# Kernel optimization log

Hardware: AMD Instinct MI355X
Metric: run time of the kernel (lower is better)

Reference implementation:

```python
import jax, jax.numpy as jnp
from jax import lax
import numpy as np

D_MODEL = 2048
BATCH = 4
SEQ = 2048
DEPTH = 2

GRID_W = 64
CTX_LEN = 256
LRU_WIDTH = 1024
LRU_BLOCKS = 8
LRU_BLOCK_W = LRU_WIDTH // LRU_BLOCKS
LRU_C = 8.0
CONV_W = 4
MLA_HEADS = 8
MLA_Q_RANK = 512
MLA_KV_RANK = 256
MLA_NOPE = 128
MLA_ROPE = 64
MLA_V = 128
MLA_SCALE = (MLA_NOPE + MLA_ROPE) ** -0.5
SWA_HEADS = 16
SWA_KV_HEADS = 4
SWA_HEAD_DIM = 64
SWA_REP = SWA_HEADS // SWA_KV_HEADS
SWA_SCALE = SWA_HEAD_DIM ** -0.5
WINDOW = 128
BLOCK = 128
N_BRANCH = 3
BRANCH_W = 1024
MIX_COLS = (LRU_WIDTH, LRU_WIDTH, MLA_Q_RANK, MLA_KV_RANK, MLA_ROPE,
            SWA_HEADS * SWA_HEAD_DIM, SWA_KV_HEADS * SWA_HEAD_DIM, SWA_KV_HEADS * SWA_HEAD_DIM)
MIX_IN = 4416
IN_COLS = MIX_IN + N_BRANCH * D_MODEL
FFN_HIDDEN = -(-8 * D_MODEL // (3 * 256)) * 256
ROPE_BASE = 10000.0
LN_EPS = 1e-5
RMS_EPS = 1e-6


F32 = jnp.float32


def _layer_norm(x, g, b):
    xf = x.astype(F32)
    mu = jnp.mean(xf, -1, keepdims=True)
    var = jnp.mean(jnp.square(xf - mu), -1, keepdims=True)
    return ((xf - mu) * lax.rsqrt(var + LN_EPS) * g.astype(F32) + b.astype(F32)).astype(x.dtype)


def _rms_norm(x, g):
    xf = x.astype(F32)
    return (xf * lax.rsqrt(jnp.mean(xf * xf, -1, keepdims=True) + RMS_EPS) * g.astype(F32)).astype(x.dtype)


def _axial_angles(rows, rot_dim):
    row = jnp.repeat(jnp.arange(rows, dtype=F32), GRID_W)
    col = jnp.tile(jnp.arange(GRID_W, dtype=F32), rows)
    half = rot_dim // 2
    inv = ROPE_BASE ** (-jnp.arange(0, half, 2, dtype=F32) / half)
    return row[:, None] * inv, col[:, None] * inv


def _rope_1d(x, ang):
    f = ang.shape[-1]
    cos = jnp.cos(ang)[None, :, None, :]
    sin = jnp.sin(ang)[None, :, None, :]
    x1 = x[..., :f].astype(F32)
    x2 = x[..., f:].astype(F32)
    return jnp.concatenate([x1 * cos - x2 * sin, x1 * sin + x2 * cos], -1).astype(x.dtype)


def _axial_rope(x, ang_row, ang_col):
    half = x.shape[-1] // 2
    return jnp.concatenate([_rope_1d(x[..., :half], ang_row), _rope_1d(x[..., half:], ang_col)], -1)


def _centred_dwconv(x, w, b):
    t = x.shape[1]
    left = CONV_W // 2
    xp = jnp.pad(x, ((0, 0), (left, CONV_W - 1 - left), (0, 0)))
    out = xp[:, 0:t] * w[0]
    for k in range(1, CONV_W):
        out = out + xp[:, k:k + t] * w[k]
    return out + b


def _blockdiag(x, w, b):
    xb = x.reshape(x.shape[:-1] + (LRU_BLOCKS, LRU_BLOCK_W))
    return (jnp.einsum('btnj,njk->btnk', xb, w) + b).reshape(x.shape)


def _lru_coeffs(x, wr, br, wi, bi, lam):
    r = jax.nn.sigmoid(_blockdiag(x, wr, br).astype(F32))
    i = jax.nn.sigmoid(_blockdiag(x, wi, bi).astype(F32))
    log_a = -LRU_C * r * jax.nn.softplus(-lam.astype(F32))
    a = jnp.exp(log_a)
    mult = jnp.sqrt(-jnp.expm1(2.0 * log_a))
    return a, mult * i * x.astype(F32)


def _lin_combine(left, right):
    a_l, b_l = left
    a_r, b_r = right
    return a_l * a_r, a_r * b_l + b_r


def _linear_scan(a, b, h0):
    b = b.at[:, 0].add(a[:, 0] * h0)
    return lax.associative_scan(_lin_combine, (a, b), axis=1)[1]


def _rglru(xl, xc, lp):
    xl = _centred_dwconv(xl, lp['conv_w'], lp['conv_b'])
    xc = _centred_dwconv(xc, lp['conv_w'], lp['conv_b'])
    h0 = jnp.zeros((xl.shape[0], xl.shape[2]), F32)
    rev = lambda t: jnp.flip(t, axis=1)
    hs_l, hs_c = [], []
    for d in range(2):
        prm = (lp['lru_wr'][d], lp['lru_br'][d], lp['lru_wi'][d], lp['lru_bi'][d], lp['lru_lambda'][d])
        a_c, b_c = _lru_coeffs(xc, *prm)
        a_l, b_l = _lru_coeffs(xl, *prm)
        if d == 1:
            a_c, b_c, a_l, b_l = rev(a_c), rev(b_c), rev(a_l), rev(b_l)
        s_c = _linear_scan(a_c, b_c, h0)
        s_l = _linear_scan(a_l, b_l, s_c[:, -1])
        if d == 1:
            s_c, s_l = rev(s_c), rev(s_l)
        hs_l.append(s_l)
        hs_c.append(s_c)
    return hs_l[0] + hs_l[1], hs_c[0] + hs_c[1]


def _mla_q(q_lin, lp, ang):
    bsz, t, _ = q_lin.shape
    q = (_rms_norm(q_lin, lp['mla_q_norm']) @ lp['mla_w_q_up']).reshape(bsz, t, MLA_HEADS, MLA_NOPE + MLA_ROPE)
    q_nope, q_rope = q[..., :MLA_NOPE], q[..., MLA_NOPE:]
    if ang is not None:
        q_rope = _axial_rope(q_rope, *ang)
    return jnp.concatenate([q_nope, q_rope], -1)


def _mla_kv(kv_lin, kr_lin, lp, ang):
    bsz, t, _ = kv_lin.shape
    kv = (_rms_norm(kv_lin, lp['mla_kv_norm']) @ lp['mla_w_kv_up']).reshape(bsz, t, MLA_HEADS, MLA_NOPE + MLA_V)
    k_nope, v = kv[..., :MLA_NOPE], kv[..., MLA_NOPE:]
    k_rope = kr_lin[:, :, None, :]
    if ang is not None:
        k_rope = _axial_rope(k_rope, *ang)
    k = jnp.concatenate([k_nope, jnp.broadcast_to(k_rope, (bsz, t, MLA_HEADS, MLA_ROPE))], -1)
    return k, v


def _softmax_attend(q, k, v, scale):
    s = jnp.einsum('bqhd,bkhd->bhqk', q, k).astype(F32) * scale
    p = jax.nn.softmax(s, axis=-1).astype(v.dtype)
    return jnp.einsum('bhqk,bkhd->bqhd', p, v)


def _blocked_attend(q, k, v, scale):
    bsz, t, h, dk = q.shape
    nb = t // BLOCK
    qb = jnp.moveaxis(q.reshape(bsz, nb, BLOCK, h, dk), 1, 0)
    out = lax.map(lambda qi: _softmax_attend(qi, k, v, scale), qb)
    return jnp.moveaxis(out, 0, 1).reshape(bsz, t, h * v.shape[-1])


def _swa_latent(q, k, v, kc, vc, sinks):
    bsz, s, _, d = q.shape
    g, r, nb = SWA_KV_HEADS, SWA_REP, s // BLOCK
    qb = q.reshape(bsz, nb, BLOCK, g, r, d)

    def band(t):
        tp = jnp.pad(t, ((0, 0), (BLOCK, BLOCK), (0, 0), (0, 0))).reshape(bsz, nb + 2, BLOCK, g, d)
        return jnp.concatenate([tp[:, :-2], tp[:, 1:-1], tp[:, 2:]], axis=2)

    kb, vb = band(k), band(v)
    s_band = jnp.einsum('bnqgrd,bnkgd->bgrnqk', qb, kb).astype(F32) * SWA_SCALE
    qpos = jnp.arange(nb)[:, None, None] * BLOCK + jnp.arange(BLOCK)[None, :, None]
    kpos = jnp.arange(nb)[:, None, None] * BLOCK - BLOCK + jnp.arange(3 * BLOCK)[None, None, :]
    valid = (jnp.abs(kpos - qpos) <= WINDOW) & (kpos >= 0) & (kpos < s)
    s_band = jnp.where(valid, s_band, -jnp.inf)
    s_ctx = jnp.einsum('bnqgrd,bcgd->bgrnqc', qb, kc).astype(F32) * SWA_SCALE
    sink = jnp.broadcast_to(sinks.astype(F32).reshape(g, r)[None, :, :, None, None, None], s_ctx.shape[:-1] + (1,))
    p = jax.nn.softmax(jnp.concatenate([sink, s_ctx, s_band], -1), axis=-1)
    n_ctx = kc.shape[1]
    p_ctx = p[..., 1:1 + n_ctx].astype(v.dtype)
    p_band = p[..., 1 + n_ctx:].astype(v.dtype)
    out = (jnp.einsum('bgrnqc,bcgd->bnqgrd', p_ctx, vc)
           + jnp.einsum('bgrnqk,bnkgd->bnqgrd', p_band, vb))
    return out.reshape(bsz, s, SWA_HEADS * d)


def _swa_context(qc, kc, vc, sinks):
    bsz, n_ctx, _, d = qc.shape
    g, r = SWA_KV_HEADS, SWA_REP
    qg = qc.reshape(bsz, n_ctx, g, r, d)
    s = jnp.einsum('bqgrd,bkgd->bgrqk', qg, kc).astype(F32) * SWA_SCALE
    sink = jnp.broadcast_to(sinks.astype(F32).reshape(g, r)[None, :, :, None, None], s.shape[:-1] + (1,))
    p = jax.nn.softmax(jnp.concatenate([sink, s], -1), axis=-1)[..., 1:].astype(vc.dtype)
    return jnp.einsum('bgrqk,bkgd->bqgrd', p, vc).reshape(bsz, n_ctx, SWA_HEADS * d)


def _merge(gate_lin, ys, w_branch, w_out):
    yst = jnp.stack(ys, axis=2)
    z = jnp.einsum('btnw,nwd->btnd', yst, w_branch)
    gates = jax.nn.sigmoid(gate_lin.reshape(z.shape).astype(F32)).astype(z.dtype)
    return jnp.sum(gates * z, axis=2) @ w_out


def _mixer(u, uc, ang_mla, ang_swa, lp, need_ctx):
    bsz, s, _ = u.shape
    n_ctx = uc.shape[1]
    g, d = SWA_KV_HEADS, SWA_HEAD_DIM
    split_at = np.cumsum(MIX_COLS)[:-1].tolist()
    proj = u @ lp['w_in']
    projc = uc @ lp['w_in'][:, :MIX_IN]
    a_x, a_g, b_q, b_kv, b_kr, c_q, c_k, c_v = jnp.split(proj[..., :MIX_IN], split_at, axis=-1)
    a_xc, a_gc, b_qc, b_kvc, b_krc, c_qc, c_kc, c_vc = jnp.split(projc, split_at, axis=-1)

    h_l, h_c = _rglru(a_x, a_xc, lp)
    y_a = (h_l * jax.nn.gelu(a_g.astype(F32))).astype(u.dtype)

    k_b, v_b = _mla_kv(b_kv, b_kr, lp, ang_mla)
    kc_b, vc_b = _mla_kv(b_kvc, b_krc, lp, None)
    q_b = _mla_q(b_q, lp, ang_mla)
    y_b = _blocked_attend(q_b, jnp.concatenate([kc_b, k_b], 1), jnp.concatenate([vc_b, v_b], 1), MLA_SCALE)

    q_c = _axial_rope(c_q.reshape(bsz, s, SWA_HEADS, d), *ang_swa)
    k_c = _axial_rope(c_k.reshape(bsz, s, g, d), *ang_swa)
    v_c = c_v.reshape(bsz, s, g, d)
    kc_c = c_kc.reshape(bsz, n_ctx, g, d)
    vc_c = c_vc.reshape(bsz, n_ctx, g, d)
    y_c = _swa_latent(q_c, k_c, v_c, kc_c, vc_c, lp['swa_sinks'])

    y = _merge(proj[..., MIX_IN:], (y_a, y_b.astype(u.dtype), y_c.astype(u.dtype)), lp['w_branch'], lp['w_out'])
    if not need_ctx:
        return y, None
    yc_a = (h_c * jax.nn.gelu(a_gc.astype(F32))).astype(uc.dtype)
    qc_b = _mla_q(b_qc, lp, None)
    yc_b = _softmax_attend(qc_b, kc_b, vc_b, MLA_SCALE).reshape(bsz, n_ctx, MLA_HEADS * MLA_V)
    yc_c = _swa_context(c_qc.reshape(bsz, n_ctx, SWA_HEADS, d), kc_c, vc_c, lp['swa_sinks'])
    yc = _merge(uc @ lp['w_in'][:, MIX_IN:], (yc_a, yc_b.astype(uc.dtype), yc_c.astype(uc.dtype)),
                lp['w_branch'], lp['w_out'])
    return y, yc


def _swiglu(u, w_in, w_out):
    gt, up = jnp.split(u @ w_in, 2, axis=-1)
    return (jax.nn.silu(gt) * up) @ w_out


def setup_inputs(seed: int = 0) -> dict:
    key = jax.random.key(seed)
    ks = iter(jax.random.split(key, 32))
# ... rest of the reference not shown
```

## Files before the change

kernel.hip:

```cpp
#include <hip/hip_runtime.h>
#include <hip/hip_cooperative_groups.h>
#include <cstdio>
#include <cstdint>
namespace cg = cooperative_groups;

#define LAS __attribute__((address_space(3)))
typedef unsigned short bf16_t;
typedef short bf16x8 __attribute__((ext_vector_type(8)));
typedef float f32x4 __attribute__((ext_vector_type(4)));
typedef float f32x2 __attribute__((ext_vector_type(2)));
typedef unsigned u32x4 __attribute__((ext_vector_type(4)));
typedef unsigned u32x2 __attribute__((ext_vector_type(2)));

constexpr int DM = 2048, NBATCH = 4, SEQ = 2048, CTXL = 256;
constexpr int CR = NBATCH * CTXL;
constexpr int MR = CR + NBATCH * SEQ;
constexpr int INC = 10560, LDP = 10752;
constexpr int FF = 5632;
constexpr int NTH = 512;
constexpr float ALPHA = 1.41421356237f;
constexpr float LOG2E = 1.44269504089f;

constexpr size_t SZ_WIN = (size_t)LDP * 2048 * 2, SZ_WQ = (size_t)1536 * 512 * 2, SZ_WK = (size_t)1024 * 256 * 2, SZ_WV = SZ_WK;
constexpr size_t SZ_WLRU = (size_t)2 * 2 * 8 * 128 * 128 * 2, SZ_WBR = (size_t)3 * 2048 * 1024 * 2, SZ_WOUT = (size_t)2048 * 2048 * 2;
constexpr size_t SZ_WF1 = (size_t)11264 * 2048 * 2, SZ_WF2 = (size_t)2048 * 5632 * 2;
constexpr size_t OW_IN = 0, OW_Q = OW_IN + SZ_WIN, OW_K = OW_Q + SZ_WQ, OW_V = OW_K + SZ_WK, OW_LRU = OW_V + SZ_WV, OW_BR = OW_LRU + SZ_WLRU,
                 OW_OUT = OW_BR + SZ_WBR, OW_F1 = OW_OUT + SZ_WOUT, OW_F2 = OW_F1 + SZ_WF1, W_LAYER = OW_F2 + SZ_WF2;
constexpr size_t WS_PROJ = 2 * W_LAYER;
constexpr size_t WS_XV = WS_PROJ + (size_t)MR * LDP * 2;
constexpr size_t WS_U = WS_XV + (size_t)MR * 2048 * 4;
constexpr size_t WS_Y = WS_U + (size_t)MR * 2048 * 2;
constexpr size_t WS_QB = WS_Y + (size_t)MR * 3072 * 2;
constexpr size_t WS_KN = WS_QB + (size_t)MR * 1536 * 2;
constexpr size_t WS_VT = WS_KN + (size_t)MR * 1024 * 2;
constexpr size_t WS_SVT = WS_VT + (size_t)MR * 1024 * 2;
constexpr size_t WS_MB = WS_SVT + (size_t)MR * 256 * 2;
constexpr size_t WS_ADA = WS_MB + (size_t)MR * 2048 * 2;
constexpr size_t WS_RMS = WS_ADA + (size_t)2 * 5 * 12288 * 4;
constexpr size_t WS_SUM = WS_RMS + (size_t)MR * 12 * 4;
constexpr size_t WS_ROPE = WS_SUM + (size_t)2 * 144 * 1024 * 8;
constexpr size_t WS_BAR = WS_ROPE + 64 * 16 * 8;
constexpr size_t WS_END = WS_BAR + 16384;

constexpr int LDS_BYTES = 131072 + 64;

struct Args { const float* in[27]; float* out; unsigned char* ws; int ph_lo, ph_hi; };

__device__ __forceinline__ unsigned cvt_pk_bf16(float lo, float hi) { unsigned r; asm volatile("v_cvt_pk_bf16_f32 %0, %1, %2" : "=v"(r) : "v"(lo), "v"(hi)); return r; }
__device__ __forceinline__ float bflo(unsigned w) { return __uint_as_float(w << 16); }
__device__ __forceinline__ float bfhi(unsigned w) { return __uint_as_float(w & 0xffff0000u); }
__device__ __forceinline__ float bf2f(bf16_t v) { return __uint_as_float((unsigned)v << 16); }
__device__ __forceinline__ float sigmoidf_(float x) { return 1.0f / (1.0f + __expf(-x)); }
__device__ __forceinline__ float wave_sum(float v) {
#pragma unroll
    for (int o = 32; o >= 1; o >>= 1) v += __shfl_xor(v, o);
    return v;
}
__device__ __forceinline__ float xmax16(float x) { const unsigned u = __float_as_uint(x); auto r = __builtin_amdgcn_permlane16_swap(u, u, false, false); return fmaxf(__uint_as_float(r[0]), __uint_as_float(r[1])); }
__device__ __forceinline__ float xmax32(float x) { const unsigned u = __float_as_uint(x); auto r = __builtin_amdgcn_permlane32_swap(u, u, false, false); return fmaxf(__uint_as_float(r[0]), __uint_as_float(r[1])); }
__device__ __forceinline__ int opaque_tid() { int t = threadIdx.x; asm volatile("" : "+v"(t)); return t; }
__device__ __forceinline__ int ada_row(int R) { return R < CR ? 4 : (R - CR) >> 11; }

namespace pg8 {
constexpr int BM = 256, BK = 64, HALF = 128, HTB = HALF * BK * 2, STAGE_BYTES = 8 * HTB;
__device__ __forceinline__ int lds_byte(int r, int c) { const int st = (r >> 4) * 2 + (c >> 5), rr = r & 15, cc = c & 31, ob = rr * 64 + cc * 2; return st * 1024 + (ob ^ (((ob >> 9) & 1) << 5)); }
__device__ __forceinline__ void stage_rc(int b, int& R, int& C) { const int st = b / 1024, sb = b % 1024, swz = sb ^ (((sb >> 9) & 1) << 5); R = (st >> 1) * 16 + swz / 64; C = (st & 1) * 32 + (swz % 64) / 2; }
__device__ __forceinline__ int perm32(int rho) { const int n = rho >> 4, i = rho & 15; return 8 * (i >> 2) + 4 * n + (i & 3); }

struct Unit { int pm, pn, z; };
struct Gemm { const bf16_t* A; const bf16_t* Bt; int lda, ldb, K; long zA, zB; };

struct Order {
    int nM, nN, pm0, pn0, nwg;
    __device__ __forceinline__ void init(int nM_, int nN_, int pm0_, int pn0_) { nM = nM_; nN = nN_; pm0 = pm0_; pn0 = pn0_; nwg = nM_ * nN_; }
    __device__ __forceinline__ void map(int L, Unit& u) const {
        int wgid = L; { const int q = nwg / 8, r = nwg % 8, xcd = wgid % 8, off = wgid / 8; wgid = (xcd < r ? xcd * (q + 1) : r * (q + 1) + (xcd - r) * q) + off; }
        const int nig = 8 * nN, gid = wgid / nig, fm = gid * 8, gsz = (nM - fm) < 8 ? (nM - fm) : 8;
        u.pm = pm0 + fm + ((wgid % nig) % gsz); u.pn = pn0 + (wgid % nig) / gsz;
    }
};
template <int ZREP, bool ZSPREAD = false> struct Sched {
    Order a, b; int G, c;
    __device__ __forceinline__ bool next(int i, Unit& u) const {
        if (ZSPREAD) { const int L = i * G + c; if (L >= a.nwg * ZREP) return false; const int t = L / ZREP; u.z = L - t * ZREP; a.map(t, u); return true; }
        const int rnd = i / ZREP; u.z = i - rnd * ZREP; int L = rnd * G + c;
        if (L < a.nwg) { a.map(L, u); return true; }
        L -= a.nwg; if (L < b.nwg) { b.map(L, u); return true; }
        return false;
    }
};

template <class Epi, class SchedT>
__device__ __forceinline__ void gemm_phase(LAS unsigned char* lds, const Gemm g, const SchedT& S, const Epi& E) {
    const int tid = opaque_tid(), wid = __builtin_amdgcn_readfirstlane(tid >> 6), lane = tid & 63, wr = wid >> 2, wc = wid & 3, fr = lane & 15, fq = lane >> 4;
    int K = g.K; asm volatile("" : "+s"(K)); const int nt = K / BK;
    unsigned voffA[2], voffB[2];
#pragma unroll
    for (int i = 0; i < 2; ++i) { int R, C; stage_rc(tid * 16 + i * 8192, R, C); const int Rb = Epi::PERM ? ((R & ~31) + perm32(R & 31)) : R;
        voffA[i] = (unsigned)(R * g.lda + C) * 2u; voffB[i] = (unsigned)(Rb * g.ldb + C) * 2u; }
    const size_t kstep = (size_t)(BK * 2);
    const size_t hstepA = (size_t)HALF * g.lda * 2, hstepB = (size_t)HALF * g.ldb * 2;
    const size_t tstepA = 2 * hstepA, tstepB = 2 * hstepB;
    const unsigned ldsw = (unsigned)wid * 1024u;
    const int aoff = lds_byte(wr * 64 + fr, fq * 8), boff = lds_byte(wc * 32 + fr, fq * 8);
#define PG8_SA(b, h) (((b) * 2 + (h)) * HTB)
#define PG8_SB(b, h) ((4 + (b) * 2 + (h)) * HTB)
#define PG8_STAGE(bufoff, gbase, voff) do { _Pragma("unroll") for (int _i = 0; _i < 2; ++_i) \
        __builtin_amdgcn_global_load_lds((const unsigned*)((const char*)(gbase) + (voff)[_i]), (LAS unsigned*)(lds + (bufoff) + ldsw + _i * 8192), 16, 0, 0); } while (0)
#define PG8_LDA(dst, b, h) do { _Pragma("unroll") for (int m = 0; m < 4; ++m) _Pragma("unroll") for (int k = 0; k < 2; ++k) dst[m][k] = *(const LAS bf16x8*)(lds + PG8_SA(b, h) + aoff + m * 2048 + k * 1024); } while (0)
#define PG8_LDB(dst, b, h) do { _Pragma("unroll") for (int n = 0; n < 2; ++n) _Pragma("unroll") for (int k = 0; k < 2; ++k) dst[n][k] = *(const LAS bf16x8*)(lds + PG8_SB(b, h) + boff + n * 2048 + k * 1024); } while (0)
#define PG8_MMA(ai, bj, At, Bt) do { __builtin_amdgcn_s_setprio(1); _Pragma("unroll") for (int m = 0; m < 4; ++m) _Pragma("unroll") for (int n = 0; n < 2; ++n) _Pragma("unroll") for (int k = 0; k < 2; ++k) \
        acc[ai][bj][m][n] = __builtin_amdgcn_mfma_f32_16x16x32_bf16(Bt[n][k], At[m][k], acc[ai][bj][m][n], 0, 0, 0); __builtin_amdgcn_s_setprio(0); } while (0)
#define PG8_WAIT_V(n) asm volatile("s_waitcnt vmcnt(" #n ")" ::: "memory")
#define PG8_WAIT_L(n) asm volatile("s_waitcnt lgkmcnt(" #n ")" ::: "memory")
#define PG8_BAR __builtin_amdgcn_s_barrier()
#define PG8_SCHED __builtin_amdgcn_sched_barrier(0)
    Unit cur, nxt; int ui = 0;
    if (!S.next(0, cur)) return;
    f32x4 acc[2][2][4][2];
#pragma unroll
    for (int a = 0; a < 2; ++a)
#pragma unroll
        for (int b = 0; b < 2; ++b)
#pragma unroll
            for (int m = 0; m < 4; ++m)
#pragma unroll
                for (int n = 0; n < 2; ++n) acc[a][b][m][n] = (f32x4){0.f, 0.f, 0.f, 0.f};
    bf16x8 At[4][2], B0[2][2], B1[2][2];
    const char* cA = (const char*)g.A + (long)cur.z * g.zA + (size_t)cur.pm * tstepA; const char* cB = (const char*)g.Bt + (long)cur.z * g.zB + (size_t)cur.pn * tstepB;
    PG8_STAGE(PG8_SB(0, 0), cB, voffB); PG8_STAGE(PG8_SB(0, 1), cB + hstepB, voffB); PG8_STAGE(PG8_SA(0, 0), cA, voffA); PG8_STAGE(PG8_SA(0, 1), cA + hstepA, voffA);
    if (wr == 1) PG8_BAR;
    PG8_WAIT_V(2); PG8_BAR;
    PG8_STAGE(PG8_SB(1, 0), cB + kstep, voffB); PG8_STAGE(PG8_SA(1, 0), cA + kstep, voffA); PG8_STAGE(PG8_SB(1, 1), cB + hstepB + kstep, voffB);
    PG8_WAIT_V(6); PG8_BAR;
    for (;;) {
        const bool has_next = S.next(ui + 1, nxt);
        const char* nA = has_next ? (const char*)g.A + (long)nxt.z * g.zA + (size_t)nxt.pm * tstepA : cA; const char* nB = has_next ? (const char*)g.Bt + (long)nxt.z * g.zB + (size_t)nxt.pn * tstepB : cB;
        for (int t = 0; t < nt; t += 2) {
            const bool last = (t == nt - 2);
            const char* a1 = cA + (size_t)(t + 1) * kstep;
            const char* a2 = last ? nA : cA + (size_t)(t + 2) * kstep; const char* b2 = last ? nB : cB + (size_t)(t + 2) * kstep;
            const char* a3 = a2 + kstep; const char* b3 = b2 + kstep;
// ... 306 lines not shown
        }
#pragma nounroll
        for (int z = 0; z < 3; ++z)
            conv_job(T, tbase, a.in[19] + ((size_t)l * 3 + z) * 1024 * 2048, 2048, 2048, 1024, 2048, 0, nullptr, (bf16_t*)(wl + OW_BR) + (size_t)z * 2048 * 1024);
        conv_job(T, tbase, a.in[20] + (size_t)l * 2048 * 2048, 2048, 2048, 2048, 2048, 0, nullptr, (bf16_t*)(wl + OW_OUT));
        conv_job(T, tbase, a.in[23] + (size_t)l * 2048 * 11264, 11264, 11264, 2048, 11264, 1, nullptr, (bf16_t*)(wl + OW_F1));
        conv_job(T, tbase, a.in[24] + (size_t)l * FF * 2048, 2048, 2048, FF, 2048, 0, nullptr, (bf16_t*)(wl + OW_F2));
    }
    __syncthreads();
}

__device__ __forceinline__ void phase_ada(LAS unsigned char* lds, const Args& a) {
    LAS float* act = (LAS float*)lds;
    LAS float* red = act + 5 * 2048;
    const int tid = opaque_tid(), G = gridDim.x;
    float* ada = (float*)(a.ws + WS_ADA);
    __syncthreads();
    for (int i = tid; i < 5 * 2048; i += NTH) { const int r = i >> 11, k = i & 2047; const float v = r < 4 ? a.in[1][r * 2048 + k] : a.in[3][k]; act[i] = v / (1.0f + __expf(-v)); }
    __syncthreads();
    const int cgp = tid & 7, kg = tid >> 3;
    for (int unit = blockIdx.x; unit < 2 * 384; unit += G) {
        const int l = unit / 384, n0 = (unit % 384) * 32;
        const float* w = a.in[4] + (size_t)l * 2048 * 12288 + n0 + cgp * 4;
        f32x4 acc[5];
#pragma unroll
        for (int r = 0; r < 5; ++r) acc[r] = (f32x4){0.f, 0.f, 0.f, 0.f};
#pragma unroll 8
        for (int kk = 0; kk < 32; ++kk) {
            const int k = kg * 32 + kk;
            const f32x4 wv = __builtin_nontemporal_load((const f32x4*)(w + (size_t)k * 12288));
#pragma unroll
            for (int r = 0; r < 5; ++r) acc[r] += wv * act[r * 2048 + k];
        }
#pragma unroll
        for (int r = 0; r < 5; ++r)
#pragma unroll
            for (int j = 0; j < 4; ++j) red[(kg * 5 + r) * 32 + cgp * 4 + j] = acc[r][j];
        __syncthreads();
        if (tid < 160) { const int r = tid >> 5, col = tid & 31; float s = 0.f;
            for (int q = 0; q < 64; ++q) s += red[(q * 5 + r) * 32 + col];
            ada[(size_t)(l * 5 + r) * 12288 + n0 + col] = s + a.in[5][l * 12288 + n0 + col]; }
        __syncthreads();
    }
}

__device__ __forceinline__ void phase_rope_table(const Args& a) {
    if (blockIdx.x != 0) return;
    float* tab = (float*)(a.ws + WS_ROPE);
    for (int e = threadIdx.x; e < 1024; e += NTH) {
        const int pos = e >> 4, i = e & 15;
        double inv = 1.0; for (int q = 0; q < i; ++q) inv *= 0.56234132519034908;
        const float ang = (float)pos * (float)inv;
        double x = (double)ang;
        const double kq = rint(x * 0.15915494309189535);
        x = (x - kq * 6.283185307179586) - kq * 2.4492935982947064e-16;
        const double x2 = x * x;
        double ts = x, ss = x, tc = 1.0, cs = 1.0;
        for (int q = 1; q <= 15; ++q) { ts *= -x2 / (double)((2 * q) * (2 * q + 1)); ss += ts; tc *= -x2 / (double)((2 * q - 1) * (2 * q)); cs += tc; }
        tab[e * 2] = (float)cs; tab[e * 2 + 1] = (float)ss;
    }
}

__device__ __forceinline__ void phase_init_u(const Args& a) {
    const int tid_ = opaque_tid(); const int lane = tid_ & 63, gw = blockIdx.x * 8 + (tid_ >> 6), nw = gridDim.x * 8;
    float* XV = (float*)(a.ws + WS_XV); bf16_t* U = (bf16_t*)(a.ws + WS_U);
    const float* ada = (const float*)(a.ws + WS_ADA);
    for (int R = gw; R < MR; R += nw) {
        const float* src = R < CR ? a.in[2] + (size_t)R * 2048 : a.in[0] + (size_t)(R - CR) * 2048;
        const float* ar = ada + (size_t)ada_row(R) * 12288;
#pragma unroll
        for (int i = 0; i < 8; ++i) {
            const int c = (i * 64 + lane) * 4;
            const f32x4 v = *(const f32x4*)(src + c);
            *(f32x4*)(XV + (size_t)R * 2048 + c) = v;
            const f32x4 sh = *(const f32x4*)(ar + c), sc = *(const f32x4*)(ar + 2048 + c);
            *(u32x2*)(U + (size_t)R * 2048 + c) = pg8::pack4(v * (sc + 1.0f) + sh);
        }
    }
}

__device__ __forceinline__ void phase_ln(const Args& a, int R0, const float* g, const float* b, const float* mod  , float* out, const float* part = nullptr, int npart = 0, const float* cgate = nullptr) {
    const int tid_ = opaque_tid(); const int lane = tid_ & 63, gw = blockIdx.x * 8 + (tid_ >> 6), nw = gridDim.x * 8;
    float* XV = (float*)(a.ws + WS_XV); bf16_t* U = (bf16_t*)(a.ws + WS_U);
    for (int R = R0 + gw; R < MR; R += nw) {
        f32x4 v[8]; float s = 0.f;
#pragma unroll
        for (int i = 0; i < 8; ++i) v[i] = *(const f32x4*)(XV + (size_t)R * 2048 + (i * 64 + lane) * 4);
        if (npart && R < CR) {
#pragma unroll
            for (int i = 0; i < 8; ++i) {
                const int c = (i * 64 + lane) * 4; f32x4 acc = (f32x4){0.f, 0.f, 0.f, 0.f};
                for (int z = 0; z < npart; ++z) acc += *(const f32x4*)(part + ((size_t)z * CR + R) * 2048 + c);
                v[i] = v[i] * ALPHA + *(const f32x4*)(cgate + c) * acc;
            }
        }
#pragma unroll
        for (int i = 0; i < 8; ++i) s += (v[i][0] + v[i][1]) + (v[i][2] + v[i][3]);
        const float mean = wave_sum(s) * (1.0f / 2048.0f);
        float q = 0.f;
#pragma unroll
        for (int i = 0; i < 8; ++i) { v[i] = v[i] - mean; q += (v[i][0] * v[i][0] + v[i][1] * v[i][1]) + (v[i][2] * v[i][2] + v[i][3] * v[i][3]); }
        const float rstd = rsqrtf(wave_sum(q) * (1.0f / 2048.0f) + 1e-5f);
        const float* ar = mod ? mod + (size_t)ada_row(R) * 12288 : nullptr;
#pragma unroll
        for (int i = 0; i < 8; ++i) {
            const int c = (i * 64 + lane) * 4;
            const f32x4 y = v[i] * rstd * *(const f32x4*)(g + c) + *(const f32x4*)(b + c);
            if (out) { *(f32x4*)(out + (size_t)(R - CR) * 2048 + c) = y; }
            else {
                *(f32x4*)(XV + (size_t)R * 2048 + c) = y;
                const f32x4 sh = *(const f32x4*)(ar + c), sc = *(const f32x4*)(ar + 2048 + c);
                *(u32x2*)(U + (size_t)R * 2048 + c) = pg8::pack4(y * (sc + 1.0f) + sh);
            }
        }
    }
}

__device__ __forceinline__ void phase_svt(LAS unsigned char* lds, const Args& a) {
    LAS bf16_t* T = (LAS bf16_t*)lds;
    const bf16_t* P = (const bf16_t*)(a.ws + WS_PROJ); bf16_t* SVT = (bf16_t*)(a.ws + WS_SVT);
    const int tid = opaque_tid();
    for (int tile = blockIdx.x; tile < MR / 64; tile += gridDim.x) {
        const int R0 = tile * 64;
        __syncthreads();
#pragma unroll
        for (int p = 0; p < 4; ++p) { const int idx = tid + p * NTH, tok = idx >> 5, c8 = (idx & 31) * 8;
            const u32x4 w = *(const u32x4*)(P + (size_t)(R0 + tok) * LDP + 4160 + c8);
            LAS unsigned* d = (LAS unsigned*)(T + tok * 258 + c8); d[0] = w.x; d[1] = w.y; d[2] = w.z; d[3] = w.w; }
        __syncthreads();
#pragma unroll
        for (int p = 0; p < 4; ++p) { const int idx = tid + p * NTH, vr = idx & 255, kc = (idx >> 8) * 8;
            u32x4 w;
            w.x = (unsigned)T[(kc + 0) * 258 + vr] | ((unsigned)T[(kc + 1) * 258 + vr] << 16); w.y = (unsigned)T[(kc + 2) * 258 + vr] | ((unsigned)T[(kc + 3) * 258 + vr] << 16);
            w.z = (unsigned)T[(kc + 4) * 258 + vr] | ((unsigned)T[(kc + 5) * 258 + vr] << 16); w.w = (unsigned)T[(kc + 6) * 258 + vr] | ((unsigned)T[(kc + 7) * 258 + vr] << 16);
            *(u32x4*)(SVT + (size_t)vr * MR + R0 + kc) = w; }
    }
    __syncthreads();
}

template <int DK, int DK1, int DV, bool MASK, int VAR>
__device__ __forceinline__ void attn_unit(LAS unsigned char* lds, const bf16_t* Qp, int ldq, const bf16_t* K1, int ldk1, const bf16_t* K2, int ldk2, const bf16_t* Vt,
                                          int seg0, int n0t, int seg1, int n1t, int qpos0, int kpos1, float m0, float l0, float scale_log2, bf16_t* Op, int ldo) {
    constexpr int KST = DK * 2, KSZ = 64 * KST, VST = 128, VSZ = DV * VST;
    constexpr int NKC = (64 * DK / 8) / NTH, NVC = (DV * 8) / NTH, NKS = DK / 32, NDT = DV / 16;
    const int tid = opaque_tid(), wave = tid >> 6, lane = tid & 63, fr = lane & 15, g = lane >> 4;
    bf16x8 qf[2][NKS];
#pragma unroll
    for (int qs = 0; qs < 2; ++qs)
#pragma unroll
        for (int ks = 0; ks < NKS; ++ks) qf[qs][ks] = *(const bf16x8*)(Qp + (size_t)(wave * 32 + qs * 16 + fr) * ldq + ks * 32 + g * 8);
    f32x4 O[NDT][2];
#pragma unroll
    for (int dt = 0; dt < NDT; ++dt) { O[dt][0] = (f32x4){0.f, 0.f, 0.f, 0.f}; O[dt][1] = (f32x4){0.f, 0.f, 0.f, 0.f}; }
    float mrun[2] = {m0, m0}, lsum[2] = {g == 0 ? l0 : 0.f, g == 0 ? l0 : 0.f};
    const int nt = n0t + n1t;
    const int grp = wave >> 2;
    const int wv = __builtin_amdgcn_readfirstlane(wave);
    constexpr int NKW = KSZ / 1024, KWPW = (NKW + 7) / 8, NVW = VSZ / 1024, VWPW = (NVW + 7) / 8;
    static_assert(KSZ % 8192 == 0 && VSZ % 8192 == 0, "tile images are whole wave-loads, equal per wave");
    int koff[KWPW], voff[VWPW]; unsigned ksel = 0u;
#pragma unroll
    for (int i = 0; i < KWPW; ++i) {
        const int wl = wave + 8 * i, o = wl * 1024 + lane * 16, row = o / KST, pc = (o - row * KST) >> 4, ch = (pc & ~7) + ((pc & 7) ^ ((row >> 1) & 7));
        const int srow = (row & 32) + 8 * ((row >> 2) & 3) + 4 * ((row >> 4) & 1) + (row & 3);
        if (ch < DK1 / 8) koff[i] = srow * ldk1 + ch * 8; else { koff[i] = srow * ldk2 + (ch - DK1 / 8) * 8; ksel |= 1u << i; }
    }
#pragma unroll
    for (int i = 0; i < VWPW; ++i) {
        const int wl = wave + 8 * i, o = wl * 1024 + lane * 16, row = o >> 7, pc = (o & 127) >> 4, ch = pc ^ ((row >> 1) & 7);
        voff[i] = row * MR + ch * 8;
    }
    const int swz = (fr >> 1) & 7, offE = (g ^ swz) * 16, offO = ((4 + g) ^ swz) * 16;
#define ATT_DMA_K(trow, buf) do { const bf16_t* b1_ = K1 + (size_t)(trow) * ldk1; const bf16_t* b2_ = (DK1 < DK) ? K2 + (size_t)(trow) * ldk2 : b1_; \
        _Pragma("unroll") for (int i = 0; i < KWPW; ++i) if (koff[i] >= 0) { const bf16_t* src_ = ((DK1 < DK) && ((ksel >> i) & 1u)) ? b2_ + koff[i] : b1_ + koff[i]; \
            __builtin_amdgcn_global_load_lds((const unsigned*)src_, (LAS unsigned*)(lds + (buf) * KSZ + (wv + 8 * i) * 1024), 16, 0, 0); } } while (0)
#define ATT_DMA_V(trow, buf) do { const bf16_t* bv_ = Vt + (trow); \
        _Pragma("unroll") for (int i = 0; i < VWPW; ++i) if (voff[i] >= 0) \
            __builtin_amdgcn_global_load_lds((const unsigned*)(bv_ + voff[i]), (LAS unsigned*)(lds + 2 * KSZ + (buf) * VSZ + (wv + 8 * i) * 1024), 16, 0, 0); } while (0)
#define ATT_VMWAIT asm volatile("s_waitcnt vmcnt(0)" ::: "memory")
#define ATT_ROW(t) ((t) < n0t ? seg0 + (t) * 64 : seg1 + ((t) - n0t) * 64)
#define ATT_BAR do { asm volatile("s_waitcnt lgkmcnt(0)" ::: "memory"); __builtin_amdgcn_s_barrier(); asm volatile("" ::: "memory"); } while (0)
#define ATT_KLD(dst, i) dst = *(const LAS bf16x8*)(kb + ((i) & 3) * 16 * KST + ((i) >> 3) * 128 + ((((i) >> 2) & 1) ? offO : offE))
#define ATT_X(bufk) do { const LAS unsigned char* kb = lds + (bufk) * KSZ + fr * KST; \
        constexpr int XG = 2, NXG = NKS * 4 / XG;     \
        bf16x8 afr[2][XG]; \
        _Pragma("unroll") for (int q = 0; q < XG; ++q) ATT_KLD(afr[0][q], q); \
        _Pragma("unroll") for (int gi = 0; gi < NXG; ++gi) { \
            if (gi + 1 < NXG) { _Pragma("unroll") for (int q = 0; q < XG; ++q) ATT_KLD(afr[(gi + 1) & 1][q], (gi + 1) * XG + q); } \
            __builtin_amdgcn_sched_barrier(0); \
            _Pragma("unroll") for (int q = 0; q < XG; ++q) { const int i_ = gi * XG + q, kt = i_ & 3, ks = i_ >> 2; \
                s[kt][0] = __builtin_amdgcn_mfma_f32_16x16x32_bf16(afr[gi & 1][q], qf[0][ks], ks == 0 ? (f32x4){0.f, 0.f, 0.f, 0.f} : s[kt][0], 0, 0, 0); \
                s[kt][1] = __builtin_amdgcn_mfma_f32_16x16x32_bf16(afr[gi & 1][q], qf[1][ks], ks == 0 ? (f32x4){0.f, 0.f, 0.f, 0.f} : s[kt][1], 0, 0, 0); } \
            __builtin_amdgcn_sched_barrier(0); } } while (0)
    f32x4 s[4][2];
    bf16x8 pf[2][2];
    __syncthreads();
    ATT_DMA_K(ATT_ROW(0), 0); ATT_DMA_V(ATT_ROW(0), 0); ATT_DMA_K(ATT_ROW(1), 1);
    ATT_VMWAIT;
    __syncthreads();
    if (grp == 1) ATT_BAR;
    ATT_X(0);
    ATT_BAR;
#pragma nounroll
    for (int t = 0; t < nt; ++t) {
        if (grp == 1) { if (t + 2 < nt) ATT_DMA_K(ATT_ROW(t + 2), t & 1); if (t + 1 < nt) ATT_DMA_V(ATT_ROW(t + 1), (t + 1) & 1); }
        const bool masked = MASK && (t >= n0t);
        const int kp0 = kpos1 + (t - n0t) * 64 + g * 8;
#pragma unroll
        for (int qs = 0; qs < 2; ++qs) {
            const int qp = qpos0 + wave * 32 + qs * 16 + fr;
            float mx = -INFINITY;
#pragma unroll
            for (int kt = 0; kt < 4; ++kt)
#pragma unroll
                for (int j = 0; j < 4; ++j) {
                    float v = s[kt][qs][j];
                    if (masked) { const int dlt = kp0 + (kt >> 1) * 32 + (kt & 1) * 4 + j - qp; if (dlt > 128 || dlt < -128) v = -INFINITY; s[kt][qs][j] = v; }
                    mx = fmaxf(mx, v);
                }
            mx = xmax32(xmax16(mx));
            const float mn = fmaxf(mrun[qs], mx);
            const float al = __builtin_amdgcn_exp2f(mrun[qs] - mn);
            mrun[qs] = mn;
#pragma unroll
            for (int dt = 0; dt < NDT; ++dt) O[dt][qs] = O[dt][qs] * al;
            float ps = 0.f;
#pragma unroll
            for (int kt = 0; kt < 4; ++kt)
#pragma unroll
                for (int j = 0; j < 4; ++j) { const float p = __builtin_amdgcn_exp2f(s[kt][qs][j] - mn); s[kt][qs][j] = p; ps += p; }
            lsum[qs] = lsum[qs] * al + ps;
#pragma unroll
            for (int s2 = 0; s2 < 2; ++s2) {
                u32x4 w; w.x = cvt_pk_bf16(s[2 * s2][qs][0], s[2 * s2][qs][1]); w.y = cvt_pk_bf16(s[2 * s2][qs][2], s[2 * s2][qs][3]);
                w.z = cvt_pk_bf16(s[2 * s2 + 1][qs][0], s[2 * s2 + 1][qs][1]); w.w = cvt_pk_bf16(s[2 * s2 + 1][qs][2], s[2 * s2 + 1][qs][3]);
                pf[qs][s2] = __builtin_bit_cast(bf16x8, w);
            }
        }
        if (grp == 0) ATT_VMWAIT;
        ATT_BAR;
        if (grp == 0) { if (t + 2 < nt) ATT_DMA_K(ATT_ROW(t + 2), t & 1); if (t + 1 < nt) ATT_DMA_V(ATT_ROW(t + 1), (t + 1) & 1); }
        {
            const LAS unsigned char* vb = lds + 2 * KSZ + (t & 1) * VSZ + fr * VST;
            constexpr int NIT = 2 * NDT, GSZ = 2, NGR = NIT / GSZ;
            bf16x8 vf[2][GSZ];
#define ATT_VLD(dst, i) dst = *(const LAS bf16x8*)(vb + ((i) % NDT) * 16 * VST + (((i) / NDT) ? offO : offE))
#pragma unroll
            for (int q = 0; q < GSZ; ++q) ATT_VLD(vf[0][q], q);
#pragma unroll
            for (int gi = 0; gi < NGR; ++gi) {
                if (gi + 1 < NGR) {
#pragma unroll
                    for (int q = 0; q < GSZ; ++q) ATT_VLD(vf[(gi + 1) & 1][q], (gi + 1) * GSZ + q);
                }
                __builtin_amdgcn_sched_barrier(0);
#pragma unroll
                for (int q = 0; q < GSZ; ++q) {
                    const int i = gi * GSZ + q, dt = i % NDT, s2 = i / NDT;
                    O[dt][0] = __builtin_amdgcn_mfma_f32_16x16x32_bf16(vf[gi & 1][q], pf[0][s2], O[dt][0], 0, 0, 0);
                    O[dt][1] = __builtin_amdgcn_mfma_f32_16x16x32_bf16(vf[gi & 1][q], pf[1][s2], O[dt][1], 0, 0, 0);
                }
                __builtin_amdgcn_sched_barrier(0);
            }
#undef ATT_VLD
        }
        if (t + 1 < nt) ATT_X((t + 1) & 1);
        if (grp == 1) ATT_VMWAIT;
        ATT_BAR;
    }
    if (grp == 0) ATT_BAR;
#pragma unroll
    for (int qs = 0; qs < 2; ++qs) {
        float l = lsum[qs]; l += __shfl_xor(l, 16); l += __shfl_xor(l, 32);
        const float inv = 1.0f / l;
        bf16_t* orow = Op + (size_t)(wave * 32 + qs * 16 + fr) * ldo + g * 4;
#pragma unroll
        for (int dt = 0; dt < NDT; ++dt) *(u32x2*)(orow + dt * 16) = pg8::pack4(O[dt][qs] * inv);
    }
#undef ATT_DMA_K
#undef ATT_DMA_V
#undef ATT_VMWAIT
#undef ATT_ROW
#undef ATT_BAR
#undef ATT_X
#undef ATT_KLD
}

template <int VAR>
__device__ __forceinline__ void phase_attention(LAS unsigned char* lds, const Args& a, int l, bool need_ctx) {
    const bf16_t* P = (const bf16_t*)(a.ws + WS_PROJ); const bf16_t* QB = (const bf16_t*)(a.ws + WS_QB); const bf16_t* KN = (const bf16_t*)(a.ws + WS_KN);
    const bf16_t* VT = (const bf16_t*)(a.ws + WS_VT); const bf16_t* SVT = (const bf16_t*)(a.ws + WS_SVT); bf16_t* Y = (bf16_t*)(a.ws + (VAR ? WS_END : WS_Y));
    const int G = gridDim.x;
    const int nmla = 256 + (need_ctx ? 32 : 0), nswa = 512 + (need_ctx ? 64 : 0);
    const float mla_sc = 0.07216878364870322f * LOG2E, swa_sc = 0.125f * LOG2E;
    for (int un = blockIdx.x; un < nmla + nswa; un += G) {
        if (VAR == 2 && un >= nmla) continue;
        if (VAR == 3 && un < nmla) continue;
        if (un < nmla) {
            if (un < 256) {
                const int xcd = un & 7, slot = un >> 3, pair = xcd * 4 + (slot >> 3);
                const int b = pair >> 3, h = pair & 7, qb = slot & 7;
                const int qrow = CR + b * SEQ + qb * 256;
                attn_unit<192, 128, 128, false, VAR>(lds, QB + (size_t)qrow * 1536 + h * 192, 1536, KN + h * 128, 1024, P + 2816, LDP, VT + (size_t)h * 128 * MR,
// ... 7 lines not shown
        } else {
            const int us = un - nmla;
            if (us < 512) {
                const int xcd = us & 7, slot = ((us >> 3) & 31) + 32 * (us >> 8), pair = xcd * 2 + (slot >> 5);
                const int b = pair >> 2, gk = pair & 3, h = gk * 4 + ((slot >> 3) & 3), qb = slot & 7;
                const int q0 = qb * 256, qrow = CR + b * SEQ + q0;
                const int ks = q0 >= 128 ? q0 - 128 : 0, ke = q0 + 384 < SEQ ? q0 + 384 : SEQ;
                const float sink = a.in[18][l * 16 + h] * LOG2E;
                attn_unit<64, 64, 64, true, VAR>(lds, P + (size_t)qrow * LDP + 2880 + h * 64, LDP, P + 3904 + gk * 64, LDP, nullptr, 0, SVT + (size_t)gk * 64 * MR,
                                            b * CTXL, 4, CR + b * SEQ + ks, (ke - ks) >> 6, q0, ks, sink, 1.0f, swa_sc, Y + (size_t)qrow * 3072 + 2048 + h * 64, 3072);
            } else {
                const int u2 = us - 512, b = u2 >> 4, h = u2 & 15, gk = h >> 2;
                const int qrow = b * CTXL;
                const float sink = a.in[18][l * 16 + h] * LOG2E;
                attn_unit<64, 64, 64, true, VAR>(lds, P + (size_t)qrow * LDP + 2880 + h * 64, LDP, P + 3904 + gk * 64, LDP, nullptr, 0, SVT + (size_t)gk * 64 * MR,
                                            b * CTXL, 4, 0, 0, 0, 0, sink, 1.0f, swa_sc, Y + (size_t)qrow * 3072 + 2048 + h * 64, 3072);
            }
        }
    }
}

__device__ __forceinline__ float gelu_tanh(float x) {
    const float u2 = 1.5957691216057308f * (x + 0.044715f * x * x * x);
    return x * __builtin_amdgcn_rcpf(1.0f + __builtin_amdgcn_exp2f(-u2 * LOG2E));
}
__device__ __forceinline__ void chunk_info(int ck, int& b, int& cs, int& seqrow0, int& seqlen) {
    if (ck < 16) { b = ck >> 2; cs = ck & 3; seqrow0 = b * CTXL; seqlen = CTXL; } else { const int k2 = ck - 16; b = k2 >> 5; cs = k2 & 31; seqrow0 = CR + b * SEQ; seqlen = SEQ; }
}
__device__ __forceinline__ void lruA_prefetch(const bf16_t* P, int ck, int n, int tid, u32x4 (&raw)[3]) {
    int b, cs, seqrow0, seqlen; chunk_info(ck, b, cs, seqrow0, seqlen);
#pragma unroll
    for (int i = 0; i < 3; ++i) {
        const int idx = tid + i * NTH, rr = idx >> 4, c8 = (idx & 15) * 8, tp = cs * 64 + rr - 2;
        raw[i] = (u32x4){0u, 0u, 0u, 0u};
        if (idx < 67 * 16 && tp >= 0 && tp < seqlen) raw[i] = *(const u32x4*)(P + (size_t)(seqrow0 + tp) * LDP + n * 128 + c8);
    }
}
__device__ __forceinline__ void lruA_unit(LAS unsigned char* lds, const Args& a, int l, int ck, int n, u32x4 (&raw)[3], int nck, int nn, bool has_next) {
    LAS float* Xraw = (LAS float*)lds;
    LAS bf16_t* Xb = (LAS bf16_t*)(lds + 34304);
    LAS float* Ab = (LAS float*)(lds + 51712);
    LAS float* Bb = (LAS float*)(lds + 84480);
    LAS float* SegP = (LAS float*)(lds + 117248); LAS float* SegH = SegP + 512; LAS float* CarP = SegP + 1024; LAS float* CarH = SegP + 1536;
    const bf16_t* P = (const bf16_t*)(a.ws + WS_PROJ);
    bf16_t* HL = (bf16_t*)(a.ws + WS_U); bf16_t* PC = (bf16_t*)(a.ws + WS_MB);
    f32x2* SUM = (f32x2*)(a.ws + WS_SUM);
    const bf16_t* WL = (const bf16_t*)(a.ws + (size_t)l * W_LAYER + OW_LRU);
    const int tid = opaque_tid(), wave = tid >> 6, lane = tid & 63, fr = lane & 15, g = lane >> 4;
    int b, cs, seqrow0, seqlen; chunk_info(ck, b, cs, seqrow0, seqlen);
    const int R0 = seqrow0 + cs * 64;
    __syncthreads();
#pragma unroll
    for (int i = 0; i < 3; ++i) {
        const int idx = tid + i * NTH, rr = idx >> 4, c8 = (idx & 15) * 8;
        if (idx < 67 * 16) { LAS float* d = Xraw + rr * 128 + c8; const u32x4 w = raw[i];
            d[0] = bflo(w.x); d[1] = bfhi(w.x); d[2] = bflo(w.y); d[3] = bfhi(w.y); d[4] = bflo(w.z); d[5] = bfhi(w.z); d[6] = bflo(w.w); d[7] = bfhi(w.w); }
    }
    const int ko = wave * 16 + fr, cch = n * 128 + ko;
    bf16x8 wf[2][2][4];
#pragma unroll
    for (int d = 0; d < 2; ++d)
#pragma unroll
        for (int ri = 0; ri < 2; ++ri)
#pragma unroll
            for (int ks = 0; ks < 4; ++ks) wf[d][ri][ks] = *(const bf16x8*)(WL + ((size_t)((d * 2 + ri) * 8 + n) * 128 + ko) * 128 + ks * 32 + g * 8);
    __syncthreads();
    {
        const int ch = tid & 127, tq = tid >> 7, c2 = n * 128 + ch;
        const float* cw = a.in[7] + (size_t)l * 4 * 1024 + c2;
        const float w0 = cw[0], w1 = cw[1024], w2 = cw[2048], w3 = cw[3072], cb = a.in[8][l * 1024 + c2];
#pragma unroll 4
        for (int i = 0; i < 16; ++i) { const int t = tq * 16 + i;
            const float x = w0 * Xraw[t * 128 + ch] + w1 * Xraw[(t + 1) * 128 + ch] + w2 * Xraw[(t + 2) * 128 + ch] + w3 * Xraw[(t + 3) * 128 + ch] + cb;
            Xb[t * 136 + ch] = (bf16_t)(cvt_pk_bf16(x, 0.f) & 0xffffu); }
    }
    if (has_next) lruA_prefetch(P, nck, nn, tid, raw);
    __syncthreads();
#pragma unroll
    for (int d = 0; d < 2; ++d) {
        {
            f32x4 ar[4], ai[4];
#pragma unroll
            for (int tt = 0; tt < 4; ++tt) { ar[tt] = (f32x4){0.f, 0.f, 0.f, 0.f}; ai[tt] = (f32x4){0.f, 0.f, 0.f, 0.f}; }
#pragma unroll
            for (int ks = 0; ks < 4; ++ks)
#pragma unroll
                for (int tt = 0; tt < 4; ++tt) {
                    const bf16x8 xa = *(const LAS bf16x8*)(Xb + (tt * 16 + fr) * 136 + ks * 32 + g * 8);
                    ar[tt] = __builtin_amdgcn_mfma_f32_16x16x32_bf16(xa, wf[d][0][ks], ar[tt], 0, 0, 0);
                    ai[tt] = __builtin_amdgcn_mfma_f32_16x16x32_bf16(xa, wf[d][1][ks], ai[tt], 0, 0, 0);
                }
            const float biasr = a.in[10][(size_t)(l * 2 + d) * 1024 + cch] * -LOG2E, biasi = a.in[12][(size_t)(l * 2 + d) * 1024 + cch] * -LOG2E;
            const float sp8 = 8.0f * log1pf(__expf(-a.in[13][(size_t)(l * 2 + d) * 1024 + cch]));
#pragma unroll
            for (int tt = 0; tt < 4; ++tt)
#pragma unroll
                for (int j = 0; j < 4; ++j) {
                    const int tok = tt * 16 + g * 4 + j;
                    const float r = __builtin_amdgcn_rcpf(1.0f + __builtin_amdgcn_exp2f(ar[tt][j] * -LOG2E + biasr));
                    const float ig = __builtin_amdgcn_rcpf(1.0f + __builtin_amdgcn_exp2f(ai[tt][j] * -LOG2E + biasi));
                    const float la = -sp8 * r, aa = __builtin_amdgcn_exp2f(la * LOG2E), z = 2.0f * la;
                    const float ser = -z * (1.0f + z * (0.5f + z * (0.16666667f + z * (0.041666668f + z * (0.0083333338f + z * 0.0013888889f)))));
                    const float em = z > -0.25f ? ser : 1.0f - aa * aa;
                    Ab[tok * 128 + ko] = aa; Bb[tok * 128 + ko] = __builtin_amdgcn_sqrtf(em) * ig * bf2f(Xb[tok * 136 + ko]);
                }
        }
        __syncthreads();
        const int seg = tid >> 7, ch = tid & 127;
        {
            float cp = 1.f, h = 0.f;
#pragma unroll 4
            for (int i = 0; i < 16; ++i) { const int t = d ? seg * 16 + 15 - i : seg * 16 + i; const float aa = Ab[t * 128 + ch]; h = aa * h + Bb[t * 128 + ch]; cp *= aa; Ab[t * 128 + ch] = cp; Bb[t * 128 + ch] = h; }
            SegP[seg * 128 + ch] = cp; SegH[seg * 128 + ch] = h;
        }
        __syncthreads();
        {
            float cP = 1.f, cH = 0.f;
            if (d == 0) { for (int s2 = 0; s2 < seg; ++s2) { const float p = SegP[s2 * 128 + ch]; cH = p * cH + SegH[s2 * 128 + ch]; cP *= p; } }
            else { for (int s2 = 3; s2 > seg; --s2) { const float p = SegP[s2 * 128 + ch]; cH = p * cH + SegH[s2 * 128 + ch]; cP *= p; } }
            CarP[seg * 128 + ch] = cP; CarH[seg * 128 + ch] = cH;
            if (seg == (d ? 0 : 3)) { const float p = SegP[seg * 128 + ch]; SUM[((size_t)(d * 144 + ck)) * 1024 + n * 128 + ch] = (f32x2){p * cP, p * cH + SegH[seg * 128 + ch]}; }
        }
        __syncthreads();
#pragma unroll
        for (int p = 0; p < 2; ++p) {
            const int idx = tid + p * NTH, tok = idx >> 4, c8 = (idx & 15) * 8, sg = tok >> 4;
            float hl[8], pc[8];
#pragma unroll
            for (int e = 0; e < 8; ++e) { const float pl = Ab[tok * 128 + c8 + e]; hl[e] = Bb[tok * 128 + c8 + e] + pl * CarH[sg * 128 + c8 + e]; pc[e] = pl * CarP[sg * 128 + c8 + e]; }
            u32x4 wh, wp;
            wh.x = cvt_pk_bf16(hl[0], hl[1]); wh.y = cvt_pk_bf16(hl[2], hl[3]); wh.z = cvt_pk_bf16(hl[4], hl[5]); wh.w = cvt_pk_bf16(hl[6], hl[7]);
            wp.x = cvt_pk_bf16(pc[0], pc[1]); wp.y = cvt_pk_bf16(pc[2], pc[3]); wp.z = cvt_pk_bf16(pc[4], pc[5]); wp.w = cvt_pk_bf16(pc[6], pc[7]);
            const size_t o = ((size_t)d * MR + R0 + tok) * 1024 + n * 128 + c8;
            *(u32x4*)(HL + o) = wh; *(u32x4*)(PC + o) = wp;
        }
        if (d == 0) __syncthreads();
    }
}
__device__ __forceinline__ void phase_lruA(LAS unsigned char* lds, const Args& a, int l) {
    const int G = gridDim.x, nun = 144 * 8, tid = opaque_tid();
    const bf16_t* P = (const bf16_t*)(a.ws + WS_PROJ);
    u32x4 raw[3];
    int un = blockIdx.x;
    if (un < nun) lruA_prefetch(P, un >> 3, un & 7, tid, raw);
    for (; un < nun; un += G) { const int nx = un + G; lruA_unit(lds, a, l, un >> 3, un & 7, raw, nx >> 3, nx & 7, nx < nun); }
    __syncthreads();
}

__device__ __forceinline__ void lruC_unit(LAS unsigned char* lds, const Args& a, int ck, int n) {
    LAS float* Car = (LAS float*)lds;
    const bf16_t* P = (const bf16_t*)(a.ws + WS_PROJ); bf16_t* Y = (bf16_t*)(a.ws + WS_Y);
    const bf16_t* HL = (const bf16_t*)(a.ws + WS_U); const bf16_t* PC = (const bf16_t*)(a.ws + WS_MB);
    const f32x2* SUM = (const f32x2*)(a.ws + WS_SUM);
    const int tid = opaque_tid();
    int b, cs, seqrow0, seqlen; chunk_info(ck, b, cs, seqrow0, seqlen);
    const int R0 = seqrow0 + cs * 64;
    u32x4 h0[2], p0[2], h1[2], p1[2], ag[2];
#pragma unroll
    for (int p = 0; p < 2; ++p) {
        const int idx = tid + p * NTH, tok = idx >> 4, c8 = (idx & 15) * 8;
        const size_t o = ((size_t)R0 + tok) * 1024 + n * 128 + c8;
        h0[p] = *(const u32x4*)(HL + o); p0[p] = *(const u32x4*)(PC + o); h1[p] = *(const u32x4*)(HL + (size_t)MR * 1024 + o); p1[p] = *(const u32x4*)(PC + (size_t)MR * 1024 + o);
        ag[p] = *(const u32x4*)(P + (size_t)(R0 + tok) * LDP + 1024 + n * 128 + c8);
    }
    __syncthreads();
    if (tid < 256) {
        const int d = tid >> 7, ch = tid & 127;
        const bool isctx = ck < 16;
        const int np = d == 0 ? (isctx ? cs : 4 + cs) : (isctx ? 3 - cs : 35 - cs);
        float carry = 0.f;
        for (int j0 = 0; j0 < np; j0 += 12) {
            f32x2 v[12];
#pragma unroll
            for (int q = 0; q < 12; ++q) {
                const int j = j0 + q; int cc;
                if (d == 0) cc = isctx ? b * 4 + j : (j < 4 ? b * 4 + j : 16 + b * 32 + (j - 4));
                else cc = isctx ? b * 4 + 3 - j : (j < 4 ? b * 4 + 3 - j : 16 + b * 32 + 31 - (j - 4));
                v[q] = (f32x2){1.f, 0.f};
                if (j < np) v[q] = SUM[((size_t)(d * 144 + cc)) * 1024 + n * 128 + ch];
            }
#pragma unroll
            for (int q = 0; q < 12; ++q) carry = v[q].x * carry + v[q].y;
        }
        Car[tid] = carry;
    }
    __syncthreads();
#pragma unroll
    for (int p = 0; p < 2; ++p) {
        const int idx = tid + p * NTH, tok = idx >> 4, c8 = (idx & 15) * 8;
        const LAS float* cf = Car + c8; const LAS float* cb = Car + 128 + c8;
        float y[8];
#define LRUC_E(e, hw0, pw0, hw1, pw1, gw, HI) y[e] = ((HI ? bfhi(hw0) : bflo(hw0)) + (HI ? bfhi(pw0) : bflo(pw0)) * cf[e] + (HI ? bfhi(hw1) : bflo(hw1)) + (HI ? bfhi(pw1) : bflo(pw1)) * cb[e]) * gelu_tanh(HI ? bfhi(gw) : bflo(gw))
        LRUC_E(0, h0[p].x, p0[p].x, h1[p].x, p1[p].x, ag[p].x, 0); LRUC_E(1, h0[p].x, p0[p].x, h1[p].x, p1[p].x, ag[p].x, 1);
        LRUC_E(2, h0[p].y, p0[p].y, h1[p].y, p1[p].y, ag[p].y, 0); LRUC_E(3, h0[p].y, p0[p].y, h1[p].y, p1[p].y, ag[p].y, 1);
// ... 240 lines not shown
```

Before: 3.393 ms.

## Prefetch LN rows, batch LRU LDS loads, use shuffles for attention max

The layer-norm phase now loads the next row a wave will handle while it processes the current one, hiding global load latency at the cost of doubled row registers. In the RG-LRU gate GEMM, all LDS operand fragments and the per-token x values are loaded up front behind a scheduling barrier, and the segment scan loop is fully unrolled. The attention row-max reduction swaps permlane swaps for shfl_xor. These add register pressure, and the shuffle path may be slower than permlane.

```diff
diff --git a/kernel.hip b/kernel.hip
--- a/kernel.hip
+++ b/kernel.hip
@@ -56,8 +56,6 @@
     for (int o = 32; o >= 1; o >>= 1) v += __shfl_xor(v, o);
     return v;
 }
-__device__ __forceinline__ float xmax16(float x) { const unsigned u = __float_as_uint(x); auto r = __builtin_amdgcn_permlane16_swap(u, u, false, false); return fmaxf(__uint_as_float(r[0]), __uint_as_float(r[1])); }
-__device__ __forceinline__ float xmax32(float x) { const unsigned u = __float_as_uint(x); auto r = __builtin_amdgcn_permlane32_swap(u, u, false, false); return fmaxf(__uint_as_float(r[0]), __uint_as_float(r[1])); }
 __device__ __forceinline__ int opaque_tid() { int t = threadIdx.x; asm volatile("" : "+v"(t)); return t; }
 __device__ __forceinline__ int ada_row(int R) { return R < CR ? 4 : (R - CR) >> 11; }
 
@@ -530,10 +528,19 @@
 __device__ __forceinline__ void phase_ln(const Args& a, int R0, const float* g, const float* b, const float* mod  , float* out, const float* part = nullptr, int npart = 0, const float* cgate = nullptr) {
     const int tid_ = opaque_tid(); const int lane = tid_ & 63, gw = blockIdx.x * 8 + (tid_ >> 6), nw = gridDim.x * 8;
     float* XV = (float*)(a.ws + WS_XV); bf16_t* U = (bf16_t*)(a.ws + WS_U);
+    f32x4 vn[8];
+    if (R0 + gw < MR) {
+#pragma unroll
+        for (int i = 0; i < 8; ++i) vn[i] = *(const f32x4*)(XV + (size_t)(R0 + gw) * 2048 + (i * 64 + lane) * 4);
+    }
     for (int R = R0 + gw; R < MR; R += nw) {
         f32x4 v[8]; float s = 0.f;
 #pragma unroll
-        for (int i = 0; i < 8; ++i) v[i] = *(const f32x4*)(XV + (size_t)R * 2048 + (i * 64 + lane) * 4);
+        for (int i = 0; i < 8; ++i) v[i] = vn[i];
+        if (R + nw < MR) {
+#pragma unroll
+            for (int i = 0; i < 8; ++i) vn[i] = *(const f32x4*)(XV + (size_t)(R + nw) * 2048 + (i * 64 + lane) * 4);
+        }
         if (npart && R < CR) {
 #pragma unroll
             for (int i = 0; i < 8; ++i) {
@@ -666,7 +673,7 @@
                     if (masked) { const int dlt = kp0 + (kt >> 1) * 32 + (kt & 1) * 4 + j - qp; if (dlt > 128 || dlt < -128) v = -INFINITY; s[kt][qs][j] = v; }
                     mx = fmaxf(mx, v);
                 }
-            mx = xmax32(xmax16(mx));
+            mx = fmaxf(mx, __shfl_xor(mx, 16)); mx = fmaxf(mx, __shfl_xor(mx, 32));
             const float mn = fmaxf(mrun[qs], mx);
             const float al = __builtin_amdgcn_exp2f(mrun[qs] - mn);
             mrun[qs] = mn;
@@ -840,13 +847,23 @@
             f32x4 ar[4], ai[4];
 #pragma unroll
             for (int tt = 0; tt < 4; ++tt) { ar[tt] = (f32x4){0.f, 0.f, 0.f, 0.f}; ai[tt] = (f32x4){0.f, 0.f, 0.f, 0.f}; }
+            bf16x8 xa[4][4];
 #pragma unroll
             for (int ks = 0; ks < 4; ++ks)
 #pragma unroll
+                for (int tt = 0; tt < 4; ++tt) xa[ks][tt] = *(const LAS bf16x8*)(Xb + (tt * 16 + fr) * 136 + ks * 32 + g * 8);
+            bf16_t xv[4][4];
+#pragma unroll
+            for (int tt = 0; tt < 4; ++tt)
+#pragma unroll
+                for (int j = 0; j < 4; ++j) xv[tt][j] = Xb[(tt * 16 + g * 4 + j) * 136 + ko];
+            __builtin_amdgcn_sched_barrier(0);
+#pragma unroll
+            for (int ks = 0; ks < 4; ++ks)
+#pragma unroll
                 for (int tt = 0; tt < 4; ++tt) {
-                    const bf16x8 xa = *(const LAS bf16x8*)(Xb + (tt * 16 + fr) * 136 + ks * 32 + g * 8);
-                    ar[tt] = __builtin_amdgcn_mfma_f32_16x16x32_bf16(xa, wf[d][0][ks], ar[tt], 0, 0, 0);
-                    ai[tt] = __builtin_amdgcn_mfma_f32_16x16x32_bf16(xa, wf[d][1][ks], ai[tt], 0, 0, 0);
+                    ar[tt] = __builtin_amdgcn_mfma_f32_16x16x32_bf16(xa[ks][tt], wf[d][0][ks], ar[tt], 0, 0, 0);
+                    ai[tt] = __builtin_amdgcn_mfma_f32_16x16x32_bf16(xa[ks][tt], wf[d][1][ks], ai[tt], 0, 0, 0);
                 }
             const float biasr = a.in[10][(size_t)(l * 2 + d) * 1024 + cch] * -LOG2E, biasi = a.in[12][(size_t)(l * 2 + d) * 1024 + cch] * -LOG2E;
             const float sp8 = 8.0f * log1pf(__expf(-a.in[13][(size_t)(l * 2 + d) * 1024 + cch]));
@@ -860,14 +877,14 @@
                     const float la = -sp8 * r, aa = __builtin_amdgcn_exp2f(la * LOG2E), z = 2.0f * la;
                     const float ser = -z * (1.0f + z * (0.5f + z * (0.16666667f + z * (0.041666668f + z * (0.0083333338f + z * 0.0013888889f)))));
                     const float em = z > -0.25f ? ser : 1.0f - aa * aa;
-                    Ab[tok * 128 + ko] = aa; Bb[tok * 128 + ko] = __builtin_amdgcn_sqrtf(em) * ig * bf2f(Xb[tok * 136 + ko]);
+                    Ab[tok * 128 + ko] = aa; Bb[tok * 128 + ko] = __builtin_amdgcn_sqrtf(em) * ig * bf2f(xv[tt][j]);
                 }
         }
         __syncthreads();
         const int seg = tid >> 7, ch = tid & 127;
         {
             float cp = 1.f, h = 0.f;
-#pragma unroll 4
+#pragma unroll
             for (int i = 0; i < 16; ++i) { const int t = d ? seg * 16 + 15 - i : seg * 16 + i; const float aa = Ab[t * 128 + ch]; h = aa * h + Bb[t * 128 + ch]; cp *= aa; Ab[t * 128 + ch] = cp; Bb[t * 128 + ch] = h; }
             SegP[seg * 128 + ch] = cp; SegH[seg * 128 + ch] = h;
         }
```

After: 3.415 ms, median of 2. Within noise of the previous version (+0.6%).
